# Performance work log

Hardware: AMD Instinct MI355X
Metric: run time of the kernel (lower is better)

## Reference

```python
import jax, jax.numpy as jnp
from jax import lax
import numpy as np

D_MODEL = 1024
BATCH = 2
SEQ = 16384
DEPTH = 4

EPS = 1e-6
NEG_INF = -1e30
FORCE = 1e4
HEAD_DIM = 64
D_MIX = D_MODEL
GDN_HEADS = D_MIX // 4 // HEAD_DIM
GDN_WIDTH = GDN_HEADS * HEAD_DIM
GDN_CONV = 4
GDN_CHUNK = 64
NSA_HEADS = D_MIX // 2 // HEAD_DIM
NSA_WIDTH = NSA_HEADS * HEAD_DIM
NSA_KV_HEADS = 2
NSA_GROUP = NSA_HEADS // NSA_KV_HEADS
NSA_KV_WIDTH = NSA_KV_HEADS * HEAD_DIM
CMP_STRIDE = 16
CMP_LEN = 2 * CMP_STRIDE
SLC_BLOCK = 64
N_SELECT = 16
WINDOW = 512
Q_BLOCK = 128
CONV_WIDTH = D_MIX - GDN_WIDTH - NSA_WIDTH
CONV_K = 3
ROPE_THETA = 500000.0
ROT_DIM = HEAD_DIM // 4
D_FF = ((8 * D_MODEL + 3 * 256 - 1) // (3 * 256)) * 256
IN_SIZES = (GDN_WIDTH, GDN_WIDTH, GDN_WIDTH, GDN_WIDTH, GDN_HEADS, GDN_HEADS,
            NSA_WIDTH, NSA_KV_WIDTH, NSA_KV_WIDTH, NSA_KV_WIDTH, NSA_KV_WIDTH, NSA_KV_WIDTH, NSA_KV_WIDTH,
            3 * NSA_HEADS, CONV_WIDTH, CONV_WIDTH, CONV_WIDTH)
D_IN = sum(IN_SIZES)


def rms_norm(x, gain):
    xf = x.astype(jnp.float32)
    y = xf * lax.rsqrt(jnp.mean(xf * xf, axis=-1, keepdims=True) + EPS)
    return (y * gain.astype(jnp.float32)).astype(x.dtype)


def l2_norm(x):
    return x * lax.rsqrt(jnp.sum(x * x, axis=-1, keepdims=True) + EPS)


def causal_depthwise_conv(x, w):
    k = w.shape[0]
    return lax.conv_general_dilated(x, w[:, None, :].astype(x.dtype), window_strides=(1,),
                                    padding=[(k - 1, 0)], dimension_numbers=("NWC", "WIO", "NWC"),
                                    feature_group_count=x.shape[-1])


def rope_tables(positions):
    inv = jnp.float32(ROPE_THETA) ** (-jnp.arange(0, ROT_DIM, 2, dtype=jnp.float32) / ROT_DIM)
    ang = positions.astype(jnp.float32)[..., None] * inv
    return jnp.cos(ang), jnp.sin(ang)


def apply_partial_rope(x, cos, sin):
    extra = x.ndim - 3
    shp = cos.shape[:2] + (1,) * extra + cos.shape[-1:]
    c, s = cos.reshape(shp), sin.reshape(shp)
    half = ROT_DIM // 2
    x1 = x[..., :half].astype(jnp.float32)
    x2 = x[..., half:ROT_DIM].astype(jnp.float32)
    rot = jnp.concatenate([x1 * c - x2 * s, x2 * c + x1 * s], axis=-1).astype(x.dtype)
    return jnp.concatenate([rot, x[..., ROT_DIM:]], axis=-1)


def masked_softmax(scores, mask):
    s = jnp.where(mask, scores.astype(jnp.float32), NEG_INF)
    return jnp.where(mask, jax.nn.softmax(s, axis=-1), 0.0)


def gated_delta_rule(q, k, v, g, beta):
    b, T, h, dk = q.shape
    dv = v.shape[-1]
    n = T // GDN_CHUNK
    q = l2_norm(q.astype(jnp.float32)) * (dk ** -0.5)
    k = l2_norm(k.astype(jnp.float32))
    v = v.astype(jnp.float32)

    def chunks(t):
        return t.reshape(b, n, GDN_CHUNK, h, t.shape[-1]).transpose(0, 3, 1, 2, 4)

    qc, kc, vc = chunks(q), chunks(k), chunks(v)
    gc = g.astype(jnp.float32).reshape(b, n, GDN_CHUNK, h).transpose(0, 3, 1, 2)
    bc = beta.astype(jnp.float32).reshape(b, n, GDN_CHUNK, h).transpose(0, 3, 1, 2)
    gcum = jnp.cumsum(gc, axis=-1)
    tril = jnp.tril(jnp.ones((GDN_CHUNK, GDN_CHUNK), dtype=bool))
    strict = jnp.tril(jnp.ones((GDN_CHUNK, GDN_CHUNK), dtype=bool), -1)
    diff = gcum[..., :, None] - gcum[..., None, :]
    decay = jnp.where(tril, jnp.exp(jnp.where(tril, diff, 0.0)), 0.0)
    kb = kc * bc[..., None]
    a = jnp.where(strict, jnp.einsum("bhncd,bhnsd->bhncs", kb, kc) * decay, 0.0)
    ia = a + jnp.eye(GDN_CHUNK, dtype=jnp.float32)
    rhs = jnp.concatenate([vc * bc[..., None], kb * jnp.exp(gcum)[..., None]], axis=-1)
    sol = lax.linalg.triangular_solve(ia, rhs, left_side=True, lower=True, unit_diagonal=True)
    u, w = sol[..., :dv], sol[..., dv:]
    qk = jnp.where(tril, jnp.einsum("bhncd,bhnsd->bhncs", qc, kc) * decay, 0.0)
    q_dec = qc * jnp.exp(gcum)[..., None]
    k_dec = kc * jnp.exp(gcum[..., -1:] - gcum)[..., None]
    g_last = jnp.exp(gcum[..., -1])

    def step(state, xs):
        u_i, w_i, qd_i, kd_i, qk_i, gl_i = xs
        v_new = u_i - w_i @ state
        o_i = qd_i @ state + qk_i @ v_new
        state = state * gl_i[..., None, None] + jnp.einsum("bhck,bhcv->bhkv", kd_i, v_new)
        return state, o_i

    xs = tuple(jnp.moveaxis(t, 2, 0) for t in (u, w, q_dec, k_dec, qk, g_last))
    s0 = jnp.zeros((b, h, dk, dv), jnp.float32)
    _, o = lax.scan(step, s0, xs)
    return o.transpose(1, 0, 3, 2, 4).reshape(b, T, h, dv)


def compress_blocks(t, pe, w1, w2):
    b, T, g, d = t.shape
    nb = T // CMP_STRIDE
    blk = t.reshape(b, nb, CMP_STRIDE, g, d)
    win = jnp.concatenate([blk[:, :-1], blk[:, 1:]], axis=2) + pe[:, None, :].astype(t.dtype)
    flat = win.transpose(0, 1, 3, 2, 4).reshape(b, nb - 1, g, CMP_LEN * d)
    return jax.nn.gelu(flat @ w1) @ w2


def nsa_attention(q, k_cmp, v_cmp, k_slc, v_slc, k_win, v_win, gate_logits, cos, sin,
                  q_gain, k_gain, cmp_pe, cmp_w1, cmp_w2):
    b, T = q.shape[:2]
    G, R, dh = NSA_KV_HEADS, NSA_GROUP, HEAD_DIM
    kv = lambda t: t.reshape(b, T, G, dh)
    qn = rms_norm(q.reshape(b, T, G, R, dh), q_gain)
    qr = apply_partial_rope(qn, cos, sin)
    kc = rms_norm(compress_blocks(kv(k_cmp), cmp_pe[0], cmp_w1[0], cmp_w2[0]), k_gain[0])
    vc = compress_blocks(kv(v_cmp), cmp_pe[1], cmp_w1[1], cmp_w2[1])
    ks = apply_partial_rope(rms_norm(kv(k_slc), k_gain[1]), cos, sin)
    kw = apply_partial_rope(rms_norm(kv(k_win), k_gain[2]), cos, sin)
    nslc = T // SLC_BLOCK
    n_sel = min(N_SELECT, nslc)
    ks_blk = ks.reshape(b, nslc, SLC_BLOCK, G, dh).transpose(0, 3, 1, 2, 4)
    vs_blk = kv(v_slc).reshape(b, nslc, SLC_BLOCK, G, dh).transpose(0, 3, 1, 2, 4)
    pad = ((0, 0), (WINDOW, 0), (0, 0), (0, 0))
    kw_pad, vw_pad = jnp.pad(kw, pad), jnp.pad(kv(v_win), pad)
    gates = jax.nn.sigmoid(gate_logits.astype(jnp.float32)).reshape(b, T, G, R, 3)
    nc = kc.shape[1]
    cmp_end = jnp.arange(nc) * CMP_STRIDE + CMP_LEN - 1
    ratio = SLC_BLOCK // CMP_STRIDE
    frac = jnp.minimum(CMP_LEN, SLC_BLOCK - CMP_STRIDE * jnp.arange(ratio)).astype(jnp.float32) / CMP_LEN
    scale = dh ** -0.5
    b_ix = jnp.arange(b)[:, None, None, None]
    g_ix = jnp.arange(G)[None, :, None, None]

    def block(i):
        s = i * Q_BLOCK
        tq = s + jnp.arange(Q_BLOCK)
        q_n = lax.dynamic_slice_in_dim(qn, s, Q_BLOCK, 1)
        q_r = lax.dynamic_slice_in_dim(qr, s, Q_BLOCK, 1)
        gt = lax.dynamic_slice_in_dim(gates, s, Q_BLOCK, 1)
        cmask = cmp_end[None, :] <= tq[:, None]
        p_c = masked_softmax(jnp.einsum("bqgrd,bcgd->bgrqc", q_n, kc) * scale, cmask)
        o_c = jnp.einsum("bgrqc,bcgd->bqgrd", p_c.astype(vc.dtype), vc)
        imp = jnp.pad(p_c.sum(axis=2), ((0, 0), (0, 0), (0, 0), (0, 1))).reshape(b, G, Q_BLOCK, nslc, ratio)
        own, spill = imp @ frac, imp @ (1.0 - frac)
        slc = own + jnp.pad(spill[..., :-1], ((0, 0), (0, 0), (0, 0), (1, 0)))
        cur = (tq // SLC_BLOCK)[:, None]
        j = jnp.arange(nslc)[None, :]
        forced = (j == 0) | (j == cur) | (j == cur - 1)
        score = jnp.where(forced, FORCE, jnp.where(j <= cur, slc, -FORCE))
        _, idx = lax.top_k(score, n_sel)
        k_g = ks_blk[b_ix, g_ix, idx].reshape(b, G, Q_BLOCK, n_sel * SLC_BLOCK, dh)
        v_g = vs_blk[b_ix, g_ix, idx].reshape(b, G, Q_BLOCK, n_sel * SLC_BLOCK, dh)
        kpos = (idx[..., None] * SLC_BLOCK + jnp.arange(SLC_BLOCK)).reshape(b, G, Q_BLOCK, -1)
        smask = (kpos <= tq[:, None])[:, :, None]
        p_s = masked_softmax(jnp.einsum("bqgrd,bgqkd->bgrqk", q_r, k_g) * scale, smask)
        o_s = jnp.einsum("bgrqk,bgqkd->bqgrd", p_s.astype(v_g.dtype), v_g)
        kb = lax.dynamic_slice_in_dim(kw_pad, s, Q_BLOCK + WINDOW, 1)
        vb = lax.dynamic_slice_in_dim(vw_pad, s, Q_BLOCK + WINDOW, 1)
        kpos_w = s - WINDOW + jnp.arange(Q_BLOCK + WINDOW)
        dist = tq[:, None] - kpos_w[None, :]
        wmask = (dist >= 0) & (dist < WINDOW) & (kpos_w >= 0)[None, :]
        p_w = masked_softmax(jnp.einsum("bqgrd,bkgd->bgrqk", q_r, kb) * scale, wmask)
        o_w = jnp.einsum("bgrqk,bkgd->bqgrd", p_w.astype(vb.dtype), vb)
        return (gt[..., 0:1] * o_c + gt[..., 1:2] * o_s + gt[..., 2:3] * o_w).astype(q.dtype)

    out = lax.map(block, jnp.arange(T // Q_BLOCK))
    return out.transpose(1, 0, 2, 3, 4, 5).reshape(b, T, NSA_WIDTH)


def setup_inputs(seed: int = 0) -> dict:
    key = jax.random.key(seed)
    ks = jax.random.split(key, 20)
    f32 = jnp.float32
    nrm = lambda k, shp, sc: jax.random.normal(k, shp, f32) * sc
    gain = lambda k, shp: 1.0 + 0.02 * jax.random.normal(k, shp, f32)
    dt = jnp.exp(jax.random.uniform(ks[5], (DEPTH, GDN_HEADS), f32) * (jnp.log(0.1) - jnp.log(0.001)) + jnp.log(0.001))
    return {
        "x": nrm(ks[0], (BATCH, SEQ, D_MODEL), 1.0),
        "positions": jnp.tile(jnp.arange(SEQ, dtype=jnp.int32)[None, :], (BATCH, 1)),
        "attn_norm": gain(ks[1], (DEPTH, D_MODEL)),
        "w_in": nrm(ks[2], (DEPTH, D_MODEL, D_IN), D_MODEL ** -0.5),
        "gdn_conv_w": nrm(ks[3], (DEPTH, GDN_CONV, 3 * GDN_WIDTH), GDN_CONV ** -0.5),
        "gdn_a_log": jnp.log(jax.random.uniform(ks[4], (DEPTH, GDN_HEADS), f32, 1.0, 16.0)),
        "gdn_dt_bias": dt + jnp.log(-jnp.expm1(-dt)),
        "gdn_norm": gain(ks[6], (DEPTH, HEAD_DIM)),
        "nsa_q_norm": gain(ks[7], (DEPTH, HEAD_DIM)),
        "nsa_k_norm": gain(ks[8], (DEPTH, 3, HEAD_DIM)),
        "nsa_cmp_pe": nrm(ks[9], (DEPTH, 2, CMP_LEN, HEAD_DIM), 0.1),
        "nsa_cmp_w1": nrm(ks[10], (DEPTH, 2, CMP_LEN * HEAD_DIM, HEAD_DIM), (CMP_LEN * HEAD_DIM) ** -0.5),
        "nsa_cmp_w2": nrm(ks[11], (DEPTH, 2, HEAD_DIM, HEAD_DIM), HEAD_DIM ** -0.5),
        "conv_w": nrm(ks[12], (DEPTH, CONV_K, CONV_WIDTH), CONV_K ** -0.5),
        "w_out": nrm(ks[13], (DEPTH, D_MIX, D_MODEL), D_MIX ** -0.5),
        "ffn_norm": gain(ks[14], (DEPTH, D_MODEL)),
        "w_gate_up": nrm(ks[15], (DEPTH, D_MODEL, 2 * D_FF), D_MODEL ** -0.5),
        "w_down": nrm(ks[16], (DEPTH, D_FF, D_MODEL), D_FF ** -0.5),
    }


def reference(x, positions, attn_norm, w_in, gdn_conv_w, gdn_a_log, gdn_dt_bias, gdn_norm,
# ... rest of the reference not shown
```

## Files before the change

### kernel.hip

```cpp
#include <hip/hip_runtime.h>
#include <hip/hip_cooperative_groups.h>
#include <cstdio>
#include <cstring>
namespace cg = cooperative_groups;

#ifndef ZTEST
#define ZTEST 0
#endif
typedef unsigned short u16;
typedef unsigned int u32;
typedef __attribute__((ext_vector_type(8))) short bf16x8;
typedef __attribute__((ext_vector_type(4))) short bf16x4;
typedef __attribute__((ext_vector_type(4))) float f32x4;

constexpr int NB = 2, T = 16384, NTOK = NB * T, DM = 1024, DFF = 2816, DEPTH = 4;
constexpr int PJ = 3072;
constexpr int C_GQ = 0, C_GK = 256, C_GV = 512, C_GZ = 768, C_NQ = 1024, C_KCMP = 1536, C_VCMP = 1664,
              C_KSLC = 1792, C_VSLC = 1920, C_KWIN = 2048, C_VWIN = 2176, C_CB = 2304, C_CC = 2560, C_CX = 2816;
constexpr size_t MiB = 1ull << 20;
constexpr size_t OFF_H = 0, OFF_PROJ = 64 * MiB, OFF_SMALL = 256 * MiB, OFF_W = 260 * MiB, OFF_GDN = 288 * MiB,
                 OFF_OG = 384 * MiB, OFF_OC = 416 * MiB, OFF_VT = 480 * MiB, OFF_KC = 496 * MiB, OFF_SEL = 497 * MiB,
                 OFF_ROPE = 499 * MiB, OFF_GL = 501 * MiB, OFF_CNT = 501 * MiB + 65536;
constexpr size_t W_IN = 0, W_OUT = 6553600, W_GU = 8650752, W_DOWN = 20185088, W_C1 = 25952256, W_C2 = 26476544;
constexpr int CHUNK_B = 49152;
// ... 8 lines not shown
};


__device__ __forceinline__ int otid() { int t = threadIdx.x; asm volatile("" : "+v"(t)); return t; }
__device__ __forceinline__ int obid() { int t = blockIdx.x; asm volatile("" : "+s"(t)); return t; }
typedef const __attribute__((address_space(4))) Params* KP;
__device__ __forceinline__ KP kargs() {
  KP k = (KP)__builtin_amdgcn_kernarg_segment_ptr();
  asm volatile("" : "+s"(k));
  return k;
}

typedef __bf16 bf2_t __attribute__((ext_vector_type(2)));
typedef float f2_t __attribute__((ext_vector_type(2)));
__device__ __forceinline__ u32 pack2(float a, float b) {
  f2_t v = {a, b};
  bf2_t r = __builtin_convertvector(v, bf2_t);
  return __builtin_bit_cast(u32, r);
}
__device__ __forceinline__ u16 f2bf(float f) { return (u16)(pack2(f, 0.f) & 0xffffu); }
__device__ __forceinline__ float bf2f(u16 h) { return __uint_as_float(((u32)h) << 16); }
__device__ __forceinline__ float wave_sum(float v) {
#pragma unroll
  for (int o = 32; o; o >>= 1) v += __shfl_xor(v, o);
  return v;
}
__device__ __forceinline__ float sigmoidf_(float x) { return 1.f / (1.f + __expf(-x)); }
__device__ __forceinline__ f32x4 mfma16(bf16x8 a, bf16x8 b, f32x4 c) {
  return __builtin_amdgcn_mfma_f32_16x16x32_bf16(a, b, c, 0, 0, 0);
}
__device__ __forceinline__ bf16x8 pack8(f32x4 a, f32x4 b) {
  union { bf16x8 v; u32 u[4]; } r;
  r.u[0] = pack2(a[0], a[1]); r.u[1] = pack2(a[2], a[3]);
  r.u[2] = pack2(b[0], b[1]); r.u[3] = pack2(b[2], b[3]);
  return r.v;
}

__device__ __forceinline__ void rmsnorm_rows(const float* __restrict__ x, const float* __restrict__ gain, u16* __restrict__ h) {
  int lane = otid() & 63;
  int gw = obid() * 4 + (otid() >> 6), nw = gridDim.x * 4;
  for (int row = gw; row < NTOK; row += nw) {
    const float4* xr = (const float4*)(x + (size_t)row * DM);
    float4 v[4];
    float ss = 0.f;
#pragma unroll
    for (int i = 0; i < 4; ++i) {
      v[i] = xr[lane + 64 * i];
      ss += v[i].x * v[i].x + v[i].y * v[i].y + v[i].z * v[i].z + v[i].w * v[i].w;
    }
    ss = wave_sum(ss);
    float rs = rsqrtf(ss * (1.f / DM) + 1e-6f);
#pragma unroll
    for (int i = 0; i < 4; ++i) {
      float4 g = ((const float4*)gain)[lane + 64 * i];
      uint2 o;
      o.x = pack2(v[i].x * rs * g.x, v[i].y * rs * g.y);
      o.y = pack2(v[i].z * rs * g.z, v[i].w * rs * g.w);
      *(uint2*)(h + (size_t)row * DM + (lane + 64 * i) * 4) = o;
    }
  }
}

struct MapId { __device__ int operator()(int n) const { return n; } };
struct MapIn {
  __device__ int operator()(int n) const {
    if (n < 1024) return n;
    if (n < 2304) return n + 8;
    if (n < 3072) return n + 32;
    if (n < 3080) return n - 3072 + 1024;
    if (n < 3104) return n - 3080 + 2312;
    return -1;
  }
};
struct MapGU {
  __device__ int operator()(int n) const {
    int grp = n >> 6, r = n & 63;
    return r < 32 ? grp * 32 + r : DFF + grp * 32 + (r - 32);
  }
};
template <class Map>
__device__ __forceinline__ void transpose_tile(const float* __restrict__ src, int lds_, Map map, u16* __restrict__ dst, int ldd, int n0,
                               int k0, float* t) {
  int tid = otid();
#pragma unroll 4
  for (int i = 0; i < 16; ++i) {
    int k = i * 4 + (tid >> 6), n = tid & 63;
    int sn = map(n0 + n);
    t[k * 65 + n] = sn >= 0 ? src[(size_t)(k0 + k) * lds_ + sn] : 0.f;
  }
  __syncthreads();
#pragma unroll 4
  for (int i = 0; i < 16; ++i) {
    int n = i * 4 + (tid >> 6), k = tid & 63;
    dst[(size_t)(n0 + n) * ldd + k0 + k] = f2bf(t[k * 65 + n]);
  }
  __syncthreads();
}

__device__ __forceinline__ void convert_weights(KP p, int l, char* smem) {
  float* t = (float*)smem;
  char* W = p->ws + OFF_W;
  const int J0 = 800, J1 = J0 + 256, J2 = J1 + 1408, J3 = J2 + 704, J4 = J3 + 64, J5 = J4 + 2;
  for (int job = obid(); job < J5; job += gridDim.x) {
    if (job < J0) {
      transpose_tile(p->w_in + (size_t)l * DM * 3104, 3104, MapIn(), (u16*)(W + W_IN), 1024, (job >> 4) * 64,
                     (job & 15) * 64, t);
    } else if (job < J1) {
      int j = job - J0;
      transpose_tile(p->w_out + (size_t)l * DM * DM, 1024, MapId(), (u16*)(W + W_OUT), 1024, (j >> 4) * 64,
                     (j & 15) * 64, t);
    } else if (job < J2) {
      int j = job - J1;
      transpose_tile(p->w_gate_up + (size_t)l * DM * 2 * DFF, 2 * DFF, MapGU(), (u16*)(W + W_GU), 1024, (j >> 4) * 64,
                     (j & 15) * 64, t);
    } else if (job < J3) {
      int j = job - J2;
      transpose_tile(p->w_down + (size_t)l * DFF * DM, 1024, MapId(), (u16*)(W + W_DOWN), DFF, (j / 44) * 64,
                     (j % 44) * 64, t);
    } else if (job < J4) {
      int j = job - J3;
      int which = j >> 5, kt = j & 31;
      transpose_tile(p->cmp_w1 + (size_t)(l * 2 + which) * 2048 * 64, 64, MapId(),
                     (u16*)(W + W_C1) + (size_t)which * 64 * 2048, 2048, 0, kt * 64, t);
    } else {
      int which = job - J4;
      transpose_tile(p->cmp_w2 + (size_t)(l * 2 + which) * 64 * 64, 64, MapId(), (u16*)(W + W_C2) + which * 4096, 64, 0,
                     0, t);
    }
  }
}

#define WAIT_VM(n) asm volatile("s_waitcnt vmcnt(" #n ")" ::: "memory")
#define RAW_BAR() do { asm volatile("s_waitcnt lgkmcnt(0)" ::: "memory"); __builtin_amdgcn_s_barrier(); } while (0)
typedef __attribute__((ext_vector_type(16))) float f32x16;
template <class Epi>
__device__ __forceinline__ void gemm_phase(const u16* __restrict__ A, int lda, const u16* __restrict__ Bt, int ldb, int K, int ntm,
                           int ntn, char* smem, Epi epi) {
  const int tid = otid(), lane = tid & 63, wv = tid >> 6;
  const int wm = wv >> 1, wn = wv & 1, l31 = lane & 31, hi = lane >> 5;
  const int ntiles = ntm * ntn, nk = K >> 5;
  const int lrow = tid >> 3, lc8 = tid & 7;
  const int woff = lrow * 64 + (((lc8 & 3) ^ ((lrow >> 2) & 3)) * 16);
  const bool wodd = (lc8 >> 2) != 0;
  const int sw = (l31 >> 2) & 3;
  const int arow = (wm * 128 + l31) * 64, brow = 16384 + (wn * 64 + l31) * 64;
#define TILE_DECODE(id_, row0_, col0_, tn_)                                                  \
  do {                                                                                       \
    int xcd_ = (id_) & 7, loc_ = (id_) >> 3;                                                 \
    int per_rb_ = 8 * ntn;                                                                   \
    int rb_ = loc_ / per_rb_, rem_ = loc_ % per_rb_;                                         \
    int cb_ = rem_ >> 6, rem2_ = rem_ & 63;                                                  \
    int width_ = (cb_ + 1) * 8 <= ntn ? 8 : ntn - cb_ * 8;                                   \
    int tm_l_ = rb_ * 8 + rem2_ / width_;                                                    \
    tn_ = cb_ * 8 + rem2_ % width_;                                                          \
    row0_ = (tm_l_ * 8 + xcd_) * 256;                                                        \
    col0_ = tn_ * 128;                                                                       \
  } while (0)
#define W_LOAD(w_)                                                           \
  do {                                                                       \
    const u16* pa_ = gA + (w_) * 64;                                         \
    const u16* pb_ = gB + (w_) * 64;                                         \
    Ra0 = *(const uint4*)(pa_);           Ra1 = *(const uint4*)(pa_ + a32);  \
    Ra2 = *(const uint4*)(pa_ + 2 * a32); Ra3 = *(const uint4*)(pa_ + 3 * a32); \
    Ra4 = *(const uint4*)(pa_ + 4 * a32); Ra5 = *(const uint4*)(pa_ + 5 * a32); \
    Ra6 = *(const uint4*)(pa_ + 6 * a32); Ra7 = *(const uint4*)(pa_ + 7 * a32); \
    Rb0 = *(const uint4*)(pb_);           Rb1 = *(const uint4*)(pb_ + b32);  \
    Rb2 = *(const uint4*)(pb_ + 2 * b32); Rb3 = *(const uint4*)(pb_ + 3 * b32); \
// ... 91 lines not shown
#pragma unroll
      for (int m = 0; m < 4; ++m)
#pragma unroll
        for (int n = 0; n < 2; ++n)
#pragma unroll
          for (int g = 0; g < 4; ++g) {
            uint2 o;
            o.x = pack2(acc[m][n][g * 4 + 0], acc[m][n][g * 4 + 1]);
            o.y = pack2(acc[m][n][g * 4 + 2], acc[m][n][g * 4 + 3]);
            *(uint2*)(proj + (size_t)(rbase + m * 32) * PJ + cbase + n * 32 + g * 8) = o;
          }
    } else {
#pragma unroll
      for (int m = 0; m < 4; ++m)
#pragma unroll
        for (int g = 0; g < 4; ++g) {
          int c = cbase + g * 8 - 3072;
          if (c < 32)
            *(float4*)(small_ + (size_t)(rbase + m * 32) * 32 + c) =
                make_float4(acc[m][0][g * 4 + 0], acc[m][0][g * 4 + 1], acc[m][0][g * 4 + 2], acc[m][0][g * 4 + 3]);
        }
    }
  }
};
struct EpiResid {
  const float* xin; float* xout;
  __device__ __forceinline__ void operator()(f32x16 (&acc)[4][2], int rbase, int cbase, int tn) const {
#pragma unroll
    for (int m = 0; m < 4; ++m)
#pragma unroll
      for (int n = 0; n < 2; ++n)
#pragma unroll
        for (int g = 0; g < 4; ++g) {
          size_t idx = (size_t)(rbase + m * 32) * DM + cbase + n * 32 + g * 8;
          float4 x = *(const float4*)(xin + idx);
          x.x += acc[m][n][g * 4 + 0]; x.y += acc[m][n][g * 4 + 1]; x.z += acc[m][n][g * 4 + 2]; x.w += acc[m][n][g * 4 + 3];
          *(float4*)(xout + idx) = x;
        }
  }
};
struct EpiSwiGLU {
  u16* act;
  __device__ __forceinline__ void operator()(f32x16 (&acc)[4][2], int rbase, int cbase, int tn) const {
    int grp = cbase >> 6, c4 = cbase & 7;
#pragma unroll
    for (int m = 0; m < 4; ++m)
#pragma unroll
      for (int g = 0; g < 4; ++g) {
        float v[4];
#pragma unroll
        for (int r = 0; r < 4; ++r) {
          float gt = acc[m][0][g * 4 + r], up = acc[m][1][g * 4 + r];
          v[r] = gt / (1.f + __expf(-gt)) * up;
        }
        uint2 o;
        o.x = pack2(v[0], v[1]);
        o.y = pack2(v[2], v[3]);
        *(uint2*)(act + (size_t)(rbase + m * 32) * DFF + grp * 32 + g * 8 + c4) = o;
      }
  }
};

__device__ __forceinline__ void gdn_chunk_prep(KP p, int l, char* smem, int job) {
  const int b = job >> 10, h = (job >> 8) & 3, c = job & 255;
  const int tid = otid(), lane = tid & 63, wv = tid >> 6;
  float* sq = (float*)smem;
  float* sk = sq + 64 * 65;
  float* sv = sk + 64 * 65;
  float* sA = sv + 64 * 65;
  float* sgc = sA + 64 * 64;
  float* sbeta = sgc + 64;
  float* seg = sbeta + 64;
  float* sf2 = seg + 64;
  const u16* proj = (const u16*)(p->ws + OFF_PROJ);
  const float* small_ = (const float*)(p->ws + OFF_SMALL);
  const size_t tok0 = (size_t)b * T + c * 64;
  char* cb = p->ws + OFF_GDN + (size_t)((b * 4 + h) * 256 + c) * CHUNK_B;
  float* UT = (float*)cb;
  u16* NW = (u16*)(cb + 16384);
  u16* QD = (u16*)(cb + 24576);
  u16* KDT = (u16*)(cb + 32768);
  u16* QKM = (u16*)(cb + 40960);
  {
    int d = lane, i0 = wv * 16;
#pragma unroll
    for (int seg_ = 0; seg_ < 3; ++seg_) {
      int ch = seg_ * 256 + h * 64 + d;
      const float* cw = p->gdn_conv_w + (size_t)l * 4 * 768 + ch;
      float w0 = cw[0], w1 = cw[768], w2 = cw[1536], w3 = cw[2304];
      float* dst = seg_ == 0 ? sq : (seg_ == 1 ? sk : sv);
      float x0 = 0, x1 = 0, x2 = 0;
      int tl = c * 64 + i0;
      if (tl - 3 >= 0) x0 = bf2f(proj[(tok0 + i0 - 3) * PJ + ch]);
      if (tl - 2 >= 0) x1 = bf2f(proj[(tok0 + i0 - 2) * PJ + ch]);
      if (tl - 1 >= 0) x2 = bf2f(proj[(tok0 + i0 - 1) * PJ + ch]);
      for (int i = 0; i < 16; ++i) {
        float x3 = bf2f(proj[(tok0 + i0 + i) * PJ + ch]);
        float y = w0 * x0 + w1 * x1 + w2 * x2 + w3 * x3;
        dst[(i0 + i) * 65 + d] = y / (1.f + __expf(-y));
        x0 = x1; x1 = x2; x2 = x3;
      }
    }
  }
  if (tid < 64) {
    float gb = small_[(tok0 + tid) * 32 + h], ga = small_[(tok0 + tid) * 32 + 4 + h];
    float xx = ga + p->gdn_dt_bias[l * 4 + h];
    float sp = fmaxf(xx, 0.f) + log1pf(__expf(-fabsf(xx)));
    float g = -__expf(p->gdn_a_log[l * 4 + h]) * sp;
#pragma unroll
    for (int o = 1; o < 64; o <<= 1) {
      float t = __shfl_up(g, o);
      if (lane >= o) g += t;
    }
    float beta = sigmoidf_(gb);
    float eg = __expf(g);
    sgc[tid] = g; sbeta[tid] = beta; seg[tid] = eg; sf2[tid] = beta * eg;
    if (tid == 63) ((float*)(p->ws + OFF_GL))[(b * 4 + h) * 256 + c] = eg;
  }
  __syncthreads();
  if (tid < 128) {
    float* rowp = (tid < 64 ? sq : sk) + (tid & 63) * 65;
    float ss = 0.f;
#pragma unroll 16
    for (int d = 0; d < 64; ++d) ss += rowp[d] * rowp[d];
    const float sc = rsqrtf(ss + 1e-6f) * (tid < 64 ? 0.125f : 1.f);
#pragma unroll 16
    for (int d = 0; d < 64; ++d) rowp[d] *= sc;
  }
  __syncthreads();
  {
    int ti = tid >> 4, tj = tid & 15;
    float kk[4][4], qk[4][4];
#pragma unroll
    for (int a = 0; a < 4; ++a)
#pragma unroll
      for (int bb = 0; bb < 4; ++bb) { kk[a][bb] = 0.f; qk[a][bb] = 0.f; }
    if (tj <= ti) {
      for (int d = 0; d < 64; ++d) {
        float ki[4], kj[4], qi[4];
#pragma unroll
        for (int a = 0; a < 4; ++a) {
          ki[a] = sk[(ti * 4 + a) * 65 + d];
          qi[a] = sq[(ti * 4 + a) * 65 + d];
          kj[a] = sk[(tj * 4 + a) * 65 + d];
        }
#pragma unroll
        for (int a = 0; a < 4; ++a)
#pragma unroll
          for (int bb = 0; bb < 4; ++bb) { kk[a][bb] += ki[a] * kj[bb]; qk[a][bb] += qi[a] * kj[bb]; }
      }
    }
#pragma unroll
    for (int a = 0; a < 4; ++a) {
      int i = ti * 4 + a;
      float gi = sgc[i], bi = sbeta[i];
      uint2 o;
      float qv[4];
#pragma unroll
      for (int bb = 0; bb < 4; ++bb) {
        int j = tj * 4 + bb;
        float dec = (j <= i) ? __expf(gi - sgc[j]) : 0.f;
        sA[i * 64 + j] = (j < i) ? bi * kk[a][bb] * dec : 0.f;
        qv[bb] = qk[a][bb] * dec;
      }
      o.x = pack2(qv[0], qv[1]); o.y = pack2(qv[2], qv[3]);
      *(uint2*)(QKM + i * 64 + tj * 4) = o;
    }
  }
  {
    float gl = sgc[63];
    for (int idx = tid; idx < 4096; idx += 256) {
      int i = idx >> 6, d = idx & 63;
      QD[idx] = f2bf(sq[i * 65 + d] * seg[i]);
      KDT[idx] = f2bf(sk[d * 65 + i] * __expf(gl - sgc[d]));
    }
  }
  __syncthreads();
  if (tid < 128) {
    int cidx = tid;
    const float* src = cidx < 64 ? sv + cidx : sk + (cidx - 64);
    const float* fac = cidx < 64 ? sbeta : sf2;
    float x[64];
#pragma unroll
// ... 8 lines not shown
      }
      x[i] = (s0 + s1) + (s2 + s3);
    }
    if (cidx < 64) {
#pragma unroll
      for (int i = 0; i < 64; i += 4) *(float4*)(UT + cidx * 64 + i) = make_float4(x[i], x[i + 1], x[i + 2], x[i + 3]);
    } else {
#pragma unroll
      for (int i = 0; i < 64; ++i) NW[i * 64 + (cidx - 64)] = f2bf(-x[i]);
    }
  }
  __syncthreads();
}

__device__ __forceinline__ void gdn_scan(KP p, char* smem, int sid) {
  const int b = sid >> 4, h = (sid >> 2) & 3, v0 = (sid & 3) * 16;
  const int tid = otid(), lane = tid & 63, wv = tid >> 6, l15 = lane & 15, quad = lane >> 4;
  u16* Sb = (u16*)smem;
  u16* Vb = Sb + 16 * 72;
  f32x4 S = {0.f, 0.f, 0.f, 0.f};
  { u32 z0 = 0u; asm volatile("" : "+v"(z0)); *(uint2*)(Sb + l15 * 72 + 16 * wv + quad * 4) = make_uint2(z0, z0); }
  __syncthreads();
  const char* gbase = p->ws + OFF_GDN + (size_t)((b * 4 + h) * 256) * CHUNK_B;
  const float* GL = (const float*)(p->ws + OFF_GL) + (b * 4 + h) * 256;
  float* OG = (float*)(p->ws + OFF_OG);
  const int arow = (16 * wv + l15) * 64 + quad * 8;
  f32x4 u, un;
  bf16x8 wA[2], qdA[2], qkA[2], kdA[2], wAn[2], qdAn[2], qkAn[2], kdAn[2];
  float gl, gln;
  {
    const char* cb = gbase;
    u = *(const f32x4*)((const float*)cb + (v0 + l15) * 64 + 16 * wv + quad * 4);
#pragma unroll
    for (int ks = 0; ks < 2; ++ks) {
      wA[ks] = *(const bf16x8*)((const u16*)(cb + 16384) + arow + ks * 32);
      qdA[ks] = *(const bf16x8*)((const u16*)(cb + 24576) + arow + ks * 32);
      kdA[ks] = *(const bf16x8*)((const u16*)(cb + 32768) + arow + ks * 32);
      qkA[ks] = *(const bf16x8*)((const u16*)(cb + 40960) + arow + ks * 32);
    }
    gl = GL[0];
  }
  for (int c = 0; c < 256; ++c) {
    if (c + 1 < 256) {
      const char* cb = gbase + (size_t)(c + 1) * CHUNK_B;
      un = *(const f32x4*)((const float*)cb + (v0 + l15) * 64 + 16 * wv + quad * 4);
#pragma unroll
      for (int ks = 0; ks < 2; ++ks) {
        wAn[ks] = *(const bf16x8*)((const u16*)(cb + 16384) + arow + ks * 32);
        qdAn[ks] = *(const bf16x8*)((const u16*)(cb + 24576) + arow + ks * 32);
        kdAn[ks] = *(const bf16x8*)((const u16*)(cb + 32768) + arow + ks * 32);
        qkAn[ks] = *(const bf16x8*)((const u16*)(cb + 40960) + arow + ks * 32);
      }
      gln = GL[c + 1];
    }
    bf16x8 sB0 = *(const bf16x8*)(Sb + l15 * 72 + quad * 8);
    bf16x8 sB1 = *(const bf16x8*)(Sb + l15 * 72 + 32 + quad * 8);
    f32x4 vn = u;
    vn = mfma16(wA[0], sB0, vn);
    vn = mfma16(wA[1], sB1, vn);
    f32x4 o = {0.f, 0.f, 0.f, 0.f};
    o = mfma16(qdA[0], sB0, o);
    o = mfma16(qdA[1], sB1, o);
    *(uint2*)(Vb + l15 * 72 + 16 * wv + quad * 4) = make_uint2(pack2(vn[0], vn[1]), pack2(vn[2], vn[3]));
    __syncthreads();
    bf16x8 vB0 = *(const bf16x8*)(Vb + l15 * 72 + quad * 8);
    bf16x8 vB1 = *(const bf16x8*)(Vb + l15 * 72 + 32 + quad * 8);
    o = mfma16(qkA[0], vB0, o);
    o = mfma16(qkA[1], vB1, o);
    S[0] *= gl; S[1] *= gl; S[2] *= gl; S[3] *= gl;
    S = mfma16(kdA[0], vB0, S);
    S = mfma16(kdA[1], vB1, S);
    *(uint2*)(Sb + l15 * 72 + 16 * wv + quad * 4) = make_uint2(pack2(S[0], S[1]), pack2(S[2], S[3]));
    size_t orow = (size_t)b * T + c * 64 + 16 * wv + quad * 4;
#pragma unroll
    for (int r = 0; r < 4; ++r) OG[(orow + r) * 256 + h * 64 + v0 + l15] = o[r];
    __syncthreads();
    u = un; gl = gln;
#pragma unroll
    for (int ks = 0; ks < 2; ++ks) { wA[ks] = wAn[ks]; qdA[ks] = qdAn[ks]; kdA[ks] = kdAn[ks]; qkA[ks] = qkAn[ks]; }
  }
}

__device__ __forceinline__ void gdn_finalize(KP p, int l) {
  const int lane = otid() & 63;
  int gw = obid() * 4 + (otid() >> 6), nw = gridDim.x * 4;
  const float* OG = (const float*)(p->ws + OFF_OG);
  const u16* proj = (const u16*)(p->ws + OFF_PROJ);
  u16* mix = (u16*)(p->ws + OFF_H);
  float gn = p->gdn_norm[l * 64 + lane];
  for (int row = gw; row < NTOK * 4; row += nw) {
    int t = row >> 2, h = row & 3;
    float o = OG[(size_t)t * 256 + h * 64 + lane];
    float ss = wave_sum(o * o);
    float z = bf2f(proj[(size_t)t * PJ + C_GZ + h * 64 + lane]);
    float y = o * rsqrtf(ss * (1.f / 64.f) + 1e-6f) * gn * (z / (1.f + __expf(-z)));
    mix[(size_t)t * DM + h * 64 + lane] = f2bf(ZTEST == 4 ? 0.f : y);
  }
}

__device__ __forceinline__ void rope_table(KP p) {
  float* rp = (float*)(p->ws + OFF_ROPE);
  int gt = obid() * blockDim.x + otid(), nt = gridDim.x * blockDim.x;
  for (int idx = gt; idx < NTOK * 8; idx += nt) {
    int t = idx >> 3, i = idx & 7;
    float inv = (float)pow(500000.0, -(double)i / 8.0);
    float ang = (float)p->positions[t] * inv;
    rp[t * 16 + i] = (float)cos((double)ang);
    rp[t * 16 + 8 + i] = (float)sin((double)ang);
  }
}

__device__ __forceinline__ void nsa_token_prep(KP p, int l, char* smem, int tb) {
  const int tid = otid(), lane = tid & 63, wv = tid >> 6;
  const int b = tb >> 8, blk = tb & 255;
  u16* proj = (u16*)(p->ws + OFF_PROJ);
  const float* rope = (const float*)(p->ws + OFF_ROPE);
  const size_t tok0 = (size_t)tb * 64;
  for (int r = tid; r < 768; r += 256) {
    int i = r / 12, which = r % 12;
    size_t t = tok0 + i;
    int col; const float* gain;
    if (which < 8) { col = C_NQ + which * 64; gain = p->nsa_q_norm + l * 64; }
    else if (which < 10) { col = C_KSLC + (which - 8) * 64; gain = p->nsa_k_norm + (l * 3 + 1) * 64; }
    else { col = C_KWIN + (which - 10) * 64; gain = p->nsa_k_norm + (l * 3 + 2) * 64; }
    u16* rowp = proj + t * PJ + col;
    union { uint4 q; u16 h[8]; } v[8];
    float ss = 0.f;
#pragma unroll
    for (int c = 0; c < 8; ++c) {
      v[c].q = *(const uint4*)(rowp + c * 8);
#pragma unroll
      for (int e = 0; e < 8; ++e) { float x = bf2f(v[c].h[e]); ss += x * x; }
    }
    const float rs = rsqrtf(ss * (1.f / 64.f) + 1e-6f);
    float y0[16];
#pragma unroll
    for (int e = 0; e < 16; ++e) y0[e] = bf2f(v[e >> 3].h[e & 7]) * rs * gain[e];
    if (which >= 8) {
      const float* rp = rope + t * 16;
#pragma unroll
      for (int e = 0; e < 8; ++e) {
        float c = rp[e], sn = rp[8 + e];
        float a1 = y0[e], a2 = y0[8 + e];
        y0[e] = a1 * c - a2 * sn;
        y0[8 + e] = a2 * c + a1 * sn;
      }
    }
#pragma unroll
    for (int c = 0; c < 8; ++c) {
      uint4 o;
      float y[8];
#pragma unroll
      for (int e = 0; e < 8; ++e) y[e] = c < 2 ? y0[c * 8 + e] : bf2f(v[c].h[e]) * rs * gain[c * 8 + e];
      o.x = pack2(y[0], y[1]); o.y = pack2(y[2], y[3]); o.z = pack2(y[4], y[5]); o.w = pack2(y[6], y[7]);
      *(uint4*)(rowp + c * 8) = o;
    }
  }
  u16* tt = (u16*)smem;
  for (int z = 0; z < 4; ++z) {
    int tensor = z >> 1, g = z & 1;
    int col = (tensor ? C_VWIN : C_VSLC) + g * 64;
    for (int idx = tid; idx < 4096; idx += 256) {
      int i = idx >> 6, d = idx & 63;
      tt[i * 66 + d] = proj[(tok0 + i) * PJ + col + d];
    }
    __syncthreads();
    u16* dst = (u16*)(p->ws + OFF_VT + (size_t)tensor * 8 * MiB) + ((size_t)((b * 2 + g) * 256 + blk)) * 4096;
    for (int idx = tid; idx < 4096; idx += 256) {
      int d = idx >> 6, i = idx & 63;
      dst[idx] = tt[i * 66 + d];
    }
    __syncthreads();
  }
  {
    int ch = tid;
    const float* cw = p->conv_w + (size_t)l * 3 * 256 + ch;
    float w0 = cw[0], w1 = cw[256], w2 = cw[512];
    u16* mix = (u16*)(p->ws + OFF_H);
    float p0 = 0.f, p1 = 0.f;
    if (blk > 0) {
      p0 = bf2f(proj[(tok0 - 2) * PJ + C_CC + ch]) * bf2f(proj[(tok0 - 2) * PJ + C_CX + ch]);
      p1 = bf2f(proj[(tok0 - 1) * PJ + C_CC + ch]) * bf2f(proj[(tok0 - 1) * PJ + C_CX + ch]);
    }
    for (int i = 0; i < 64; ++i) {
      size_t t = tok0 + i;
      float p2 = bf2f(proj[t * PJ + C_CC + ch]) * bf2f(proj[t * PJ + C_CX + ch]);
      float y = w0 * p0 + w1 * p1 + w2 * p2;
      mix[t * DM + 768 + ch] = f2bf(ZTEST == 5 ? 0.f : bf2f(proj[t * PJ + C_CB + ch]) * y);
      p0 = p1; p1 = p2;
    }
  }
}

__device__ __forceinline__ void nsa_compress(KP p, int l, char* smem, int job) {
  const int tid = otid(), lane = tid & 63, wv = tid >> 6, l15 = lane & 15, quad = lane >> 4;
  const int which = job >> 6, b = (job >> 5) & 1, g = (job >> 4) & 1, tile = job & 15;
  const u16* proj = (const u16*)(p->ws + OFF_PROJ);
  const u16* W1T = (const u16*)(p->ws + OFF_W + W_C1) + (size_t)which * 64 * 2048;
  const u16* W2T = (const u16*)(p->ws + OFF_W + W_C2) + which * 4096;
  const float* pe = p->cmp_pe + (size_t)(l * 2 + which) * 32 * 64;
  const int blk0 = tile * 64 + wv * 16;
  int blk = blk0 + l15;
  int blkc = blk < 1023 ? blk : 1022;
  const u16* arow = proj + ((size_t)b * T + blkc * 16) * PJ + (which ? C_VCMP : C_KCMP) + g * 64;
  f32x4 acc[4];
#pragma unroll
  for (int n = 0; n < 4; ++n) acc[n] = f32x4{0.f, 0.f, 0.f, 0.f};
  for (int ks = 0; ks < 64; ++ks) {
    int tok = ks >> 1, d0 = (ks & 1) * 32 + quad * 8;
    uint4 raw = *(const uint4*)(arow + (size_t)tok * PJ + d0);
    float4 pe0 = *(const float4*)(pe + tok * 64 + d0), pe1 = *(const float4*)(pe + tok * 64 + d0 + 4);
    union { bf16x8 v; u32 u[4]; } af;
    af.u[0] = pack2(bf2f(raw.x & 0xffff) + pe0.x, bf2f(raw.x >> 16) + pe0.y);
    af.u[1] = pack2(bf2f(raw.y & 0xffff) + pe0.z, bf2f(raw.y >> 16) + pe0.w);
    af.u[2] = pack2(bf2f(raw.z & 0xffff) + pe1.x, bf2f(raw.z >> 16) + pe1.y);
    af.u[3] = pack2(bf2f(raw.w & 0xffff) + pe1.z, bf2f(raw.w >> 16) + pe1.w);
#pragma unroll
    for (int n = 0; n < 4; ++n) {
      bf16x8 bfr = *(const bf16x8*)(W1T + (size_t)(n * 16 + l15) * 2048 + ks * 32 + quad * 8);
      acc[n] = mfma16(af.v, bfr, acc[n]);
    }
  }
  u16* hid = (u16*)smem + wv * 16 * 72;
#pragma unroll
  for (int n = 0; n < 4; ++n)
#pragma unroll
    for (int r = 0; r < 4; ++r) {
      float x = acc[n][r];
      float u = 0.7978845608028654f * (x + 0.044715f * x * x * x);
      float gl = 0.5f * x * (1.f + tanhf(u));
      hid[(quad * 4 + r) * 72 + n * 16 + l15] = f2bf(gl);
    }
  __syncthreads();
  f32x4 o2[4];
#pragma unroll
  for (int n = 0; n < 4; ++n) o2[n] = f32x4{0.f, 0.f, 0.f, 0.f};
#pragma unroll
  for (int ks = 0; ks < 2; ++ks) {
    bf16x8 af = *(const bf16x8*)(hid + l15 * 72 + ks * 32 + quad * 8);
#pragma unroll
    for (int n = 0; n < 4; ++n) {
      bf16x8 bfr = *(const bf16x8*)(W2T + (n * 16 + l15) * 64 + ks * 32 + quad * 8);
      o2[n] = mfma16(af, bfr, o2[n]);
    }
  }
  __syncthreads();
  if (which == 0) {
    u16* KC = (u16*)(p->ws + OFF_KC) + (size_t)(b * 2 + g) * 1024 * 64;
    const float* kg = p->nsa_k_norm + (l * 3 + 0) * 64;
#pragma unroll
    for (int r = 0; r < 4; ++r) {
      float ss = 0.f;
#pragma unroll
      for (int n = 0; n < 4; ++n) ss += o2[n][r] * o2[n][r];
      ss += __shfl_xor(ss, 1); ss += __shfl_xor(ss, 2); ss += __shfl_xor(ss, 4); ss += __shfl_xor(ss, 8);
      float rs = rsqrtf(ss * (1.f / 64.f) + 1e-6f);
      int row = blk0 + quad * 4 + r;
#pragma unroll
      for (int n = 0; n < 4; ++n) {
        float v = row < 1023 ? o2[n][r] * rs * kg[n * 16 + l15] : 0.f;
        KC[(size_t)row * 64 + n * 16 + l15] = f2bf(v);
      }
    }
  } else {
    u16* VCT = (u16*)(p->ws + OFF_KC + 524288) + (size_t)(b * 2 + g) * 64 * 1024;
#pragma unroll
    for (int r = 0; r < 4; ++r) {
      int row = blk0 + quad * 4 + r;
#pragma unroll
      for (int n = 0; n < 4; ++n) {
        float v = row < 1023 ? o2[n][r] : 0.f;
        VCT[(size_t)(n * 16 + l15) * 1024 + row] = f2bf(v);
      }
    }
  }
}

template <int MODE, int NT>
__device__ __forceinline__ void flash2(const u16* __restrict__ Kg, int kld, const u16* __restrict__ VTg, int vblk,
                                       int vld, int h0, int h1, char* sStage, const u16* sQw, f32x4 (&O)[4][NT],
                                       float (&lsum)[NT], const float (&inv)[NT], const u32* sSelw, float* slc,
                                       int tq0) {
  const int tid = otid(), lane = tid & 63, wv = tid >> 6, l15 = lane & 15, quad = lane >> 4;
  const int krow = tid >> 3, kc = tid & 7;
  const u16* kptr = Kg + (size_t)krow * kld + kc * 8;
  const int kw = krow * 128 + ((kc ^ ((krow >> 1) & 7)) * 16);
  const int vd = tid >> 2, vc = tid & 3;
  const u16* vptr = VTg + (size_t)vd * vld + vc * 8;
  const int vw = 4096 + vd * 64 + ((vc ^ ((vd >> 2) & 3)) * 16);
  const int jb0 = h0 >> 1, nst = (h1 >> 1) - jb0 + 1;
  uint4 S0k0, S0k1, S0v0, S0v1, S1k0, S1k1, S1v0, S1v1;
#define F2_LOAD(S, i_)                                                                             \
  do {                                                                                             \
    const int jb_ = jb0 + (i_);                                                                    \
    S##k0 = *(const uint4*)(kptr + (size_t)(jb_ * 64) * kld);                                      \
    S##k1 = *(const uint4*)(kptr + (size_t)(jb_ * 64 + 32) * kld);                                 \
    if (MODE != 2) {                                                                               \
      S##v0 = *(const uint4*)(vptr + (size_t)jb_ * vblk);                                          \
      S##v1 = *(const uint4*)(vptr + (size_t)jb_ * vblk + 32);                                     \
    }                                                                                              \
  } while (0)
#define F2_WRITE(S, slot_)                                                     \
  do {                                                                         \
// ... 523 lines not shown
```

Measured before the change: 10.41 ms.

## Vectorize and batch global loads across GDN conv, finalize, NSA prep and compress

```diff
diff --git a/kernel.hip b/kernel.hip
--- a/kernel.hip
+++ b/kernel.hip
@@ -114,7 +114,7 @@
 __device__ __forceinline__ void transpose_tile(const float* __restrict__ src, int lds_, Map map, u16* __restrict__ dst, int ldd, int n0,
                                int k0, float* t) {
   int tid = otid();
-#pragma unroll 4
+#pragma unroll
   for (int i = 0; i < 16; ++i) {
     int k = i * 4 + (tid >> 6), n = tid & 63;
     int sn = map(n0 + n);
@@ -372,23 +372,32 @@
   u16* KDT = (u16*)(cb + 32768);
   u16* QKM = (u16*)(cb + 40960);
   {
-    int d = lane, i0 = wv * 16;
+    const int d = lane, i0 = wv * 16;
+    const int tl0 = c * 64 + i0;
+    u16 raw[3][19];
 #pragma unroll
     for (int seg_ = 0; seg_ < 3; ++seg_) {
-      int ch = seg_ * 256 + h * 64 + d;
+      const int ch = seg_ * 256 + h * 64 + d;
+#pragma unroll
+      for (int i = 0; i < 19; ++i) {
+        const int rel = i0 + i - 3;
+        const size_t tk = (tl0 + i - 3 >= 0) ? (tok0 + rel) : tok0;
+        raw[seg_][i] = proj[tk * PJ + ch];
+      }
+    }
+#pragma unroll
+    for (int seg_ = 0; seg_ < 3; ++seg_) {
+      const int ch = seg_ * 256 + h * 64 + d;
       const float* cw = p->gdn_conv_w + (size_t)l * 4 * 768 + ch;
-      float w0 = cw[0], w1 = cw[768], w2 = cw[1536], w3 = cw[2304];
+      const float w0 = cw[0], w1 = cw[768], w2 = cw[1536], w3 = cw[2304];
       float* dst = seg_ == 0 ? sq : (seg_ == 1 ? sk : sv);
-      float x0 = 0, x1 = 0, x2 = 0;
-      int tl = c * 64 + i0;
-      if (tl - 3 >= 0) x0 = bf2f(proj[(tok0 + i0 - 3) * PJ + ch]);
-      if (tl - 2 >= 0) x1 = bf2f(proj[(tok0 + i0 - 2) * PJ + ch]);
-      if (tl - 1 >= 0) x2 = bf2f(proj[(tok0 + i0 - 1) * PJ + ch]);
+      float xv[19];
+#pragma unroll
+      for (int i = 0; i < 19; ++i) xv[i] = (tl0 + i - 3 >= 0) ? bf2f(raw[seg_][i]) : 0.f;
+#pragma unroll
       for (int i = 0; i < 16; ++i) {
-        float x3 = bf2f(proj[(tok0 + i0 + i) * PJ + ch]);
-        float y = w0 * x0 + w1 * x1 + w2 * x2 + w3 * x3;
+        float y = w0 * xv[i] + w1 * xv[i + 1] + w2 * xv[i + 2] + w3 * xv[i + 3];
         dst[(i0 + i) * 65 + d] = y / (1.f + __expf(-y));
-        x0 = x1; x1 = x2; x2 = x3;
       }
     }
   }
@@ -563,19 +572,37 @@
 }
 
 __device__ __forceinline__ void gdn_finalize(KP p, int l) {
-  const int lane = otid() & 63;
-  int gw = obid() * 4 + (otid() >> 6), nw = gridDim.x * 4;
+  const int lane = otid() & 63, sub = lane >> 4, q4 = (lane & 15) * 4;
+  const int gw = obid() * 4 + (otid() >> 6), nw = gridDim.x * 4;
   const float* OG = (const float*)(p->ws + OFF_OG);
   const u16* proj = (const u16*)(p->ws + OFF_PROJ);
   u16* mix = (u16*)(p->ws + OFF_H);
-  float gn = p->gdn_norm[l * 64 + lane];
-  for (int row = gw; row < NTOK * 4; row += nw) {
-    int t = row >> 2, h = row & 3;
-    float o = OG[(size_t)t * 256 + h * 64 + lane];
-    float ss = wave_sum(o * o);
-    float z = bf2f(proj[(size_t)t * PJ + C_GZ + h * 64 + lane]);
-    float y = o * rsqrtf(ss * (1.f / 64.f) + 1e-6f) * gn * (z / (1.f + __expf(-z)));
-    mix[(size_t)t * DM + h * 64 + lane] = f2bf(ZTEST == 4 ? 0.f : y);
+  const float4 gn = *(const float4*)(p->gdn_norm + l * 64 + q4);
+  for (int base = gw * 16; base < NTOK * 4; base += nw * 16) {
+    float4 o[4];
+    uint2 zr[4];
+#pragma unroll
+    for (int u = 0; u < 4; ++u) {
+      const int row = base + u * 4 + sub, t = row >> 2, h = row & 3;
+      o[u] = *(const float4*)(OG + (size_t)row * 64 + q4);
+      zr[u] = *(const uint2*)(proj + (size_t)t * PJ + C_GZ + h * 64 + q4);
+    }
+#pragma unroll
+    for (int u = 0; u < 4; ++u) {
+      const int row = base + u * 4 + sub, t = row >> 2, h = row & 3;
+      float ss = o[u].x * o[u].x + o[u].y * o[u].y + o[u].z * o[u].z + o[u].w * o[u].w;
+      ss += __shfl_xor(ss, 1); ss += __shfl_xor(ss, 2); ss += __shfl_xor(ss, 4); ss += __shfl_xor(ss, 8);
+      const float rs = rsqrtf(ss * (1.f / 64.f) + 1e-6f);
+      const float z0 = bf2f(zr[u].x & 0xffff), z1 = bf2f(zr[u].x >> 16), z2 = bf2f(zr[u].y & 0xffff), z3 = bf2f(zr[u].y >> 16);
+      const float y0 = o[u].x * rs * gn.x * (z0 / (1.f + __expf(-z0)));
+      const float y1 = o[u].y * rs * gn.y * (z1 / (1.f + __expf(-z1)));
+      const float y2 = o[u].z * rs * gn.z * (z2 / (1.f + __expf(-z2)));
+      const float y3 = o[u].w * rs * gn.w * (z3 / (1.f + __expf(-z3)));
+      uint2 w;
+      w.x = pack2(ZTEST == 4 ? 0.f : y0, ZTEST == 4 ? 0.f : y1);
+      w.y = pack2(ZTEST == 4 ? 0.f : y2, ZTEST == 4 ? 0.f : y3);
+      *(uint2*)(mix + (size_t)t * DM + h * 64 + q4) = w;
+    }
   }
 }
 
@@ -637,38 +664,78 @@
       *(uint4*)(rowp + c * 8) = o;
     }
   }
-  u16* tt = (u16*)smem;
-  for (int z = 0; z < 4; ++z) {
-    int tensor = z >> 1, g = z & 1;
-    int col = (tensor ? C_VWIN : C_VSLC) + g * 64;
-    for (int idx = tid; idx < 4096; idx += 256) {
-      int i = idx >> 6, d = idx & 63;
-      tt[i * 66 + d] = proj[(tok0 + i) * PJ + col + d];
-    }
+  {
+    u16* tt = (u16*)smem;
+    uint4 vr[4][2];
+#pragma unroll
+    for (int z = 0; z < 4; ++z) {
+      const int col = ((z >> 1) ? C_VWIN : C_VSLC) + (z & 1) * 64;
+#pragma unroll
+      for (int k = 0; k < 2; ++k) {
+        const int q = tid + k * 256, i = q >> 3, c8 = q & 7;
+        vr[z][k] = *(const uint4*)(proj + (tok0 + i) * PJ + col + c8 * 8);
+      }
+    }
+#pragma unroll
+    for (int z = 0; z < 4; ++z)
+#pragma unroll
+      for (int k = 0; k < 2; ++k) {
+        const int q = tid + k * 256, i = q >> 3, c8 = q & 7;
+        *(uint4*)(tt + (z * 64 + i) * 72 + c8 * 8) = vr[z][k];
+      }
     __syncthreads();
-    u16* dst = (u16*)(p->ws + OFF_VT + (size_t)tensor * 8 * MiB) + ((size_t)((b * 2 + g) * 256 + blk)) * 4096;
-    for (int idx = tid; idx < 4096; idx += 256) {
-      int d = idx >> 6, i = idx & 63;
-      dst[idx] = tt[i * 66 + d];
+#pragma unroll
+    for (int z = 0; z < 4; ++z) {
+      const int tensor = z >> 1, g = z & 1;
+      u16* dst = (u16*)(p->ws + OFF_VT + (size_t)tensor * 8 * MiB) + ((size_t)((b * 2 + g) * 256 + blk)) * 4096;
+#pragma unroll
+      for (int k = 0; k < 2; ++k) {
+        const int q = tid + k * 256, d = q >> 3, i8 = q & 7;
+        union { uint4 v; u16 h[8]; } o;
+#pragma unroll
+        for (int e = 0; e < 8; ++e) o.h[e] = tt[(z * 64 + i8 * 8 + e) * 72 + d];
+        *(uint4*)(dst + d * 64 + i8 * 8) = o.v;
+      }
     }
     __syncthreads();
   }
   {
-    int ch = tid;
-    const float* cw = p->conv_w + (size_t)l * 3 * 256 + ch;
-    float w0 = cw[0], w1 = cw[256], w2 = cw[512];
+    const int cg8 = (tid & 31) * 8, t8 = (tid >> 5) * 8;
     u16* mix = (u16*)(p->ws + OFF_H);
-    float p0 = 0.f, p1 = 0.f;
-    if (blk > 0) {
-      p0 = bf2f(proj[(tok0 - 2) * PJ + C_CC + ch]) * bf2f(proj[(tok0 - 2) * PJ + C_CX + ch]);
-      p1 = bf2f(proj[(tok0 - 1) * PJ + C_CC + ch]) * bf2f(proj[(tok0 - 1) * PJ + C_CX + ch]);
-    }
-    for (int i = 0; i < 64; ++i) {
-      size_t t = tok0 + i;
-      float p2 = bf2f(proj[t * PJ + C_CC + ch]) * bf2f(proj[t * PJ + C_CX + ch]);
-      float y = w0 * p0 + w1 * p1 + w2 * p2;
-      mix[t * DM + 768 + ch] = f2bf(ZTEST == 5 ? 0.f : bf2f(proj[t * PJ + C_CB + ch]) * y);
-      p0 = p1; p1 = p2;
+    union U8 { uint4 v; u16 h[8]; };
+    U8 cc[10], cx[10], cb[8];
+#pragma unroll
+    for (int k = 0; k < 10; ++k) {
+      const int rel = t8 + k - 2;
+      const bool ok = (blk > 0) || (rel >= 0);
+      const size_t tk = ok ? (tok0 + rel) : tok0;
+      cc[k].v = *(const uint4*)(proj + tk * PJ + C_CC + cg8);
+      cx[k].v = *(const uint4*)(proj + tk * PJ + C_CX + cg8);
+    }
+#pragma unroll
+    for (int k = 0; k < 8; ++k) cb[k].v = *(const uint4*)(proj + (tok0 + t8 + k) * PJ + C_CB + cg8);
+    float w0[8], w1[8], w2[8];
+    {
+      const float* cw = p->conv_w + (size_t)l * 3 * 256 + cg8;
+#pragma unroll
+      for (int e = 0; e < 8; ++e) { w0[e] = cw[e]; w1[e] = cw[256 + e]; w2[e] = cw[512 + e]; }
+    }
+    float pr[10][8];
+#pragma unroll
+    for (int k = 0; k < 10; ++k) {
+      const bool ok = (blk > 0) || (t8 + k - 2 >= 0);
+#pragma unroll
+      for (int e = 0; e < 8; ++e) pr[k][e] = ok ? bf2f(cc[k].h[e]) * bf2f(cx[k].h[e]) : 0.f;
+    }
+#pragma unroll
+    for (int k = 0; k < 8; ++k) {
+      float y[8];
+#pragma unroll
+      for (int e = 0; e < 8; ++e)
+        y[e] = bf2f(cb[k].h[e]) * (w0[e] * pr[k][e] + w1[e] * pr[k + 1][e] + w2[e] * pr[k + 2][e]);
+      uint4 o;
+      o.x = pack2(y[0], y[1]); o.y = pack2(y[2], y[3]); o.z = pack2(y[4], y[5]); o.w = pack2(y[6], y[7]);
+      *(uint4*)(mix + (tok0 + t8 + k) * DM + 768 + cg8) = o;
     }
   }
 }
@@ -687,19 +754,28 @@
   f32x4 acc[4];
 #pragma unroll
   for (int n = 0; n < 4; ++n) acc[n] = f32x4{0.f, 0.f, 0.f, 0.f};
-  for (int ks = 0; ks < 64; ++ks) {
-    int tok = ks >> 1, d0 = (ks & 1) * 32 + quad * 8;
-    uint4 raw = *(const uint4*)(arow + (size_t)tok * PJ + d0);
-    float4 pe0 = *(const float4*)(pe + tok * 64 + d0), pe1 = *(const float4*)(pe + tok * 64 + d0 + 4);
-    union { bf16x8 v; u32 u[4]; } af;
-    af.u[0] = pack2(bf2f(raw.x & 0xffff) + pe0.x, bf2f(raw.x >> 16) + pe0.y);
-    af.u[1] = pack2(bf2f(raw.y & 0xffff) + pe0.z, bf2f(raw.y >> 16) + pe0.w);
-    af.u[2] = pack2(bf2f(raw.z & 0xffff) + pe1.x, bf2f(raw.z >> 16) + pe1.y);
-    af.u[3] = pack2(bf2f(raw.w & 0xffff) + pe1.z, bf2f(raw.w >> 16) + pe1.w);
-#pragma unroll
-    for (int n = 0; n < 4; ++n) {
-      bf16x8 bfr = *(const bf16x8*)(W1T + (size_t)(n * 16 + l15) * 2048 + ks * 32 + quad * 8);
-      acc[n] = mfma16(af.v, bfr, acc[n]);
+  for (int ks0 = 0; ks0 < 64; ks0 += 4) {
+    uint4 raw[4];
+    float4 pea[4], peb[4];
+    bf16x8 bfr[4][4];
+#pragma unroll
+    for (int u = 0; u < 4; ++u) {
+      const int ks = ks0 + u, tok = ks >> 1, d0 = (ks & 1) * 32 + quad * 8;
+      raw[u] = *(const uint4*)(arow + (size_t)tok * PJ + d0);
+      pea[u] = *(const float4*)(pe + tok * 64 + d0);
+      peb[u] = *(const float4*)(pe + tok * 64 + d0 + 4);
+#pragma unroll
+      for (int n = 0; n < 4; ++n) bfr[u][n] = *(const bf16x8*)(W1T + (size_t)(n * 16 + l15) * 2048 + ks * 32 + quad * 8);
+    }
+#pragma unroll
+    for (int u = 0; u < 4; ++u) {
+      union { bf16x8 v; u32 w[4]; } af;
+      af.w[0] = pack2(bf2f(raw[u].x & 0xffff) + pea[u].x, bf2f(raw[u].x >> 16) + pea[u].y);
+      af.w[1] = pack2(bf2f(raw[u].y & 0xffff) + pea[u].z, bf2f(raw[u].y >> 16) + pea[u].w);
+      af.w[2] = pack2(bf2f(raw[u].z & 0xffff) + peb[u].x, bf2f(raw[u].z >> 16) + peb[u].y);
+      af.w[3] = pack2(bf2f(raw[u].w & 0xffff) + peb[u].z, bf2f(raw[u].w >> 16) + peb[u].w);
+#pragma unroll
+      for (int n = 0; n < 4; ++n) acc[n] = mfma16(af.v, bfr[u][n], acc[n]);
     }
   }
   u16* hid = (u16*)smem + wv * 16 * 72;
```

Measured after the change: 9.929 ms. 4.6% less time.
